# Kernel tuning notes

Hardware: AMD Instinct MI355X
Metric: run time of the kernel (lower is better)

Reference implementation:

```python
"""Hybrid decoder trunk: DEPTH layers of one parallel-head-group mixer sub-layer (Hymba-style).

Each layer: h = RMSNorm(x); a single combined input projection of h is partitioned into three
head groups, each with its own SiLU gate path:
  A) LongNet-style dilated sliding-window attention, causal, (window, dilation) in
     (128,1),(512,4),(2048,16). Every A head evaluates all three patterns with the same q/k/v and
     mixes them by their softmax denominators (log-sum-exp weights). QK-norm, NoPE.
  B) Forgetting attention (FoX): causal softmax attention with logit bias c[t]-c[s],
     c = cumsum(log sigmoid(w_f.h + b_f)). QK-norm, NoPE, 128-query blocks.
  C) Gated linear attention (GLA), chunked: S_t = diag(alpha_t) S_{t-1} + k_t^T v_t,
     o_t = q_t S_t, alpha_t = sigmoid(W2 W1 h + b)^(1/16); per-head RMS output norm.
Branch outputs times SiLU(gate) are concatenated and mapped by one output projection; residual add.
Input x: (BATCH, SEQ, D_MODEL) float32. Output: (BATCH, SEQ, D_MODEL).
"""
import jax, jax.numpy as jnp
from jax import lax
import numpy as np

D_MODEL = 2048
BATCH = 1
SEQ = 8192
DEPTH = 4

HEAD_DIM = 64
MIX_WIDTH = D_MODEL
A_WIDTH = 3 * MIX_WIDTH // 8
A_HEADS = A_WIDTH // HEAD_DIM
DILATED_BRANCHES = ((128, 1), (512, 4), (2048, 16))
BAND_BLOCK = 128
B_WIDTH = MIX_WIDTH // 4
B_HEADS = B_WIDTH // HEAD_DIM
FOX_BLOCK = 128
C_VWIDTH = MIX_WIDTH - A_WIDTH - B_WIDTH
C_HEADS = 4
C_DV = C_VWIDTH // C_HEADS
C_DK = C_DV // 2
C_KWIDTH = C_HEADS * C_DK
GATE_RANK = 16
GATE_TEMP = 16.0
GLA_CHUNK = 64
RMS_EPS = 1e-6

IN_SPLITS = (A_WIDTH, A_WIDTH, A_WIDTH, A_WIDTH,
             B_WIDTH, B_WIDTH, B_WIDTH, B_WIDTH, B_HEADS,
             C_KWIDTH, C_KWIDTH, C_VWIDTH, C_VWIDTH, GATE_RANK)
IN_WIDTH = int(sum(IN_SPLITS))
SPLIT_IDX = [int(i) for i in np.cumsum(IN_SPLITS)[:-1]]


def rms_norm(x, g):
    xf = x.astype(jnp.float32)
    y = xf * lax.rsqrt(jnp.mean(xf * xf, axis=-1, keepdims=True) + RMS_EPS)
    return (y * g.astype(jnp.float32)).astype(x.dtype)


def dilated_branch(q, k, v, window, dilation):
    """Causal dilated window attention. q,k,v: [B,S,H,hd]. Query t attends to t - j*dilation,
    j = 0..window//dilation. Returns out [B,S,H,hd] f32 and log-sum-exp [B,S,H] f32."""
    bsz, s, h, hd = q.shape
    steps = window // dilation
    L = s // dilation
    nb = -(-L // BAND_BLOCK)
    lp = nb * BAND_BLOCK

    def to_blocks(t):
        t = t.reshape(bsz, L, dilation, h, hd).transpose(0, 2, 1, 3, 4)
        t = jnp.pad(t, ((0, 0), (0, 0), (0, lp - L), (0, 0), (0, 0)))
        return t.reshape(bsz, dilation, nb, BAND_BLOCK, h, hd)

    def with_prev(t):
        prev = jnp.pad(t[:, :, :-1], ((0, 0), (0, 0), (1, 0), (0, 0), (0, 0), (0, 0)))
        return jnp.concatenate([prev, t], axis=3)

    qb = to_blocks(q)
    kb = with_prev(to_blocks(k))
    vb = with_prev(to_blocks(v))
    logits = jnp.einsum('brnqhe,brnkhe->brnhqk', qb, kb,
                        preferred_element_type=jnp.float32)
    qi = BAND_BLOCK + jnp.arange(BAND_BLOCK)
    ki = jnp.arange(2 * BAND_BLOCK)
    rel = qi[:, None] - ki[None, :]
    band = (rel >= 0) & (rel <= steps)
    key_idx = jnp.arange(nb)[:, None, None] * BAND_BLOCK - BAND_BLOCK + ki[None, None, :]
    mask = band[None] & (key_idx >= 0)
    logits = jnp.where(mask[None, None, :, None], logits, -jnp.inf)
    m = jnp.max(logits, axis=-1, keepdims=True)
    p = jnp.exp(logits - m)
    den = jnp.sum(p, axis=-1)
    out = jnp.einsum('brnhqk,brnkhe->brnqhe', p, vb.astype(jnp.float32))
    out = out / jnp.swapaxes(den, -1, -2)[..., None]
    lse = m[..., 0] + jnp.log(den)
    out = out.reshape(bsz, dilation, lp, h, hd)[:, :, :L]
    out = out.transpose(0, 2, 1, 3, 4).reshape(bsz, s, h, hd)
    lse = jnp.swapaxes(lse, -1, -2).reshape(bsz, dilation, lp, h)[:, :, :L]
    lse = lse.transpose(0, 2, 1, 3).reshape(bsz, s, h)
    return out, lse


def dilated_mixture(q, k, v):
    outs, lses = [], []
    for window, dilation in DILATED_BRANCHES:
        o, l = dilated_branch(q, k, v, window, dilation)
        outs.append(o)
        lses.append(l)
    wts = jax.nn.softmax(jnp.stack(lses), axis=0)
    return jnp.einsum('nbsh,nbshe->bshe', wts, jnp.stack(outs))


def forgetting_attention(q, k, v, log_f):
    """q,k,v: [B,S,H,hd]; log_f: [B,S,H] f32. Causal softmax with bias c[t]-c[s]."""
    bsz, s, h, hd = q.shape
    nb = s // FOX_BLOCK
    c = jnp.cumsum(log_f, axis=1)
    c_keys = jnp.swapaxes(c, 1, 2)
    qb = q.reshape(bsz, nb, FOX_BLOCK, h, hd).swapaxes(0, 1)
    cb = c.reshape(bsz, nb, FOX_BLOCK, h).swapaxes(0, 1)
    kpos = jnp.arange(s)
    vf = v.astype(jnp.float32)

    def block(args):
        qi, ci, i = args
        logits = jnp.einsum('bqhe,bkhe->bhqk', qi, k, preferred_element_type=jnp.float32)
        logits = logits + jnp.swapaxes(ci, 1, 2)[..., None] - c_keys[:, :, None, :]
        qpos = i * FOX_BLOCK + jnp.arange(FOX_BLOCK)
        logits = jnp.where(kpos[None, :] <= qpos[:, None], logits, -jnp.inf)
        p = jax.nn.softmax(logits, axis=-1)
        return jnp.einsum('bhqk,bkhe->bqhe', p, vf)

    out = lax.map(block, (qb, cb, jnp.arange(nb)))
    return out.swapaxes(0, 1).reshape(bsz, s, h, hd)


def gla_chunked(q, k, v, log_a):
    """q,k: [B,S,H,dk]; v: [B,S,H,dv]; log_a: [B,S,H,dk] f32 (<= 0). Returns [B,S,H,dv] f32."""
    bsz, s, h, dk = q.shape
    dv = v.shape[-1]
    n = s // GLA_CHUNK

    def chunks(t):
        return t.astype(jnp.float32).reshape(bsz, n, GLA_CHUNK, *t.shape[2:]).swapaxes(0, 1)

    tri = jnp.tril(jnp.ones((GLA_CHUNK, GLA_CHUNK), dtype=bool))

    def step(state, inp):
        qc, kc, vc, ac = inp
        bc = jnp.cumsum(ac, axis=1)
        diff = bc[:, :, None] - bc[:, None, :]
        decay = jnp.exp(jnp.where(tri[None, :, :, None, None], diff, -jnp.inf))
        attn = jnp.einsum('bthd,bshd,btshd->bhts', qc, kc, decay)
        o = (jnp.einsum('bhts,bshv->bthv', attn, vc)
             + jnp.einsum('bthd,bhdv->bthv', qc * jnp.exp(bc), state))
        b_last = bc[:, -1]
        new_state = (state * jnp.exp(b_last)[..., None]
                     + jnp.einsum('bshd,bshv->bhdv', kc * jnp.exp(b_last[:, None] - bc), vc))
        return new_state, o

    state0 = jnp.zeros((bsz, h, dk, dv), jnp.float32)
    _, out = lax.scan(step, state0, (chunks(q), chunks(k), chunks(v), chunks(log_a)))
    return out.swapaxes(0, 1).reshape(bsz, s, h, dv)


def hybrid_layer(x, norm_g, w_in, a_q_gain, a_k_gain, b_q_gain, b_k_gain, fox_bias,
                 gla_gate_up, gla_gate_bias, gla_out_gain, w_out):
    bsz, s, _ = x.shape
    h = rms_norm(x, norm_g)
    proj = jnp.einsum('bsd,de->bse', h, w_in)
    (aq, ak, av, az, bq, bk, bv, bz, bf, cq, ck, cv, cz, cr) = jnp.split(proj, SPLIT_IDX, axis=-1)
    scale = HEAD_DIM ** -0.5

    heads_a = lambda t: t.reshape(bsz, s, A_HEADS, HEAD_DIM)
    qa = rms_norm(heads_a(aq), a_q_gain) * scale
    ka = rms_norm(heads_a(ak), a_k_gain)
    out_a = dilated_mixture(qa, ka, heads_a(av)).reshape(bsz, s, A_WIDTH)

    heads_b = lambda t: t.reshape(bsz, s, B_HEADS, HEAD_DIM)
    qb = rms_norm(heads_b(bq), b_q_gain) * scale
    kb = rms_norm(heads_b(bk), b_k_gain)
    log_f = jax.nn.log_sigmoid(bf.astype(jnp.float32) + fox_bias.astype(jnp.float32))
    out_b = forgetting_attention(qb, kb, heads_b(bv), log_f).reshape(bsz, s, B_WIDTH)

    qc = cq.reshape(bsz, s, C_HEADS, C_DK) * (C_DK ** -0.5)
    kc = ck.reshape(bsz, s, C_HEADS, C_DK)
    vc = cv.reshape(bsz, s, C_HEADS, C_DV)
    gate_logit = jnp.einsum('bsr,rk->bsk', cr, gla_gate_up) + gla_gate_bias
    log_a = (jax.nn.log_sigmoid(gate_logit.astype(jnp.float32)) / GATE_TEMP)
    log_a = log_a.reshape(bsz, s, C_HEADS, C_DK)
    out_c = rms_norm(gla_chunked(qc, kc, vc, log_a), gla_out_gain).reshape(bsz, s, C_VWIDTH)

    mixed = jnp.concatenate([
        out_a.astype(h.dtype) * jax.nn.silu(az),
        out_b.astype(h.dtype) * jax.nn.silu(bz),
        out_c.astype(h.dtype) * jax.nn.silu(cz)], axis=-1)
    return x + jnp.einsum('bse,ed->bsd', mixed, w_out)


def setup_inputs(seed: int = 0) -> dict:
    key = jax.random.key(seed)
    ks = jax.random.split(key, 13)
    nrm = jax.random.normal
    f32 = jnp.float32
    x = nrm(ks[0], (BATCH, SEQ, D_MODEL), f32)
    norm_g = 1.0 + 0.02 * nrm(ks[1], (DEPTH, D_MODEL), f32)
    w_in = nrm(ks[2], (DEPTH, D_MODEL, IN_WIDTH), f32) * D_MODEL ** -0.5
    a_q_gain = 1.0 + 0.02 * nrm(ks[3], (DEPTH, HEAD_DIM), f32)
    a_k_gain = 1.0 + 0.02 * nrm(ks[4], (DEPTH, HEAD_DIM), f32)
    b_q_gain = 1.0 + 0.02 * nrm(ks[5], (DEPTH, HEAD_DIM), f32)
    b_k_gain = 1.0 + 0.02 * nrm(ks[6], (DEPTH, HEAD_DIM), f32)
    fox_bias = (jnp.linspace(0.0, 6.0, B_HEADS, dtype=f32)[None, :]
                + 0.1 * nrm(ks[7], (DEPTH, B_HEADS), f32))
    gla_gate_up = nrm(ks[8], (DEPTH, GATE_RANK, C_KWIDTH), f32) * GATE_RANK ** -0.5
    gla_gate_bias = 0.1 * nrm(ks[9], (DEPTH, C_KWIDTH), f32)
    gla_out_gain = 1.0 + 0.02 * nrm(ks[10], (DEPTH, C_DV), f32)
    w_out = nrm(ks[11], (DEPTH, MIX_WIDTH, D_MODEL), f32) * MIX_WIDTH ** -0.5
    return {"x": x, "norm_g": norm_g, "w_in": w_in, "a_q_gain": a_q_gain,
            "a_k_gain": a_k_gain, "b_q_gain": b_q_gain, "b_k_gain": b_k_gain,
            "fox_bias": fox_bias, "gla_gate_up": gla_gate_up, "gla_gate_bias": gla_gate_bias,
            "gla_out_gain": gla_out_gain, "w_out": w_out}


def reference(x, norm_g, w_in, a_q_gain, a_k_gain, b_q_gain, b_k_gain, fox_bias,
              gla_gate_up, gla_gate_bias, gla_out_gain, w_out):
    for layer in range(DEPTH):
        x = hybrid_layer(x, norm_g[layer], w_in[layer], a_q_gain[layer], a_k_gain[layer],
                         b_q_gain[layer], b_k_gain[layer], fox_bias[layer],
                         gla_gate_up[layer], gla_gate_bias[layer], gla_out_gain[layer],
                         w_out[layer])
    return x
```

## Files before the change

### kernel.hip

```cpp
#include <hip/hip_runtime.h>
#include <hip/hip_cooperative_groups.h>
#include <cstdio>
#include <cstdint>
namespace cg = cooperative_groups;
namespace pg8 {
#define PG8_LAS __attribute__((address_space(3)))
typedef unsigned short bf16_t;
typedef short bf16x8 __attribute__((ext_vector_type(8)));
typedef float f32x4 __attribute__((ext_vector_type(4)));
typedef unsigned u32x4 __attribute__((ext_vector_type(4)));
constexpr int BM = 256, BK = 64, HALF = 128, HTB = HALF * BK * 2  , STAGE_BYTES = 8 * HTB, NXCD = 8, WGM = 8;

__host__ __device__ __forceinline__ int lds_byte(int r, int c) { const int st = (r >> 4) * 2 + (c >> 5), rr = r & 15, cc = c & 31, ob = rr * 64 + cc * 2; return st * 1024 + (ob ^ (((ob >> 9) & 1) << 5)); }
__host__ __device__ __forceinline__ void stage_rc(int b, int& R, int& C) { const int st = b / 1024, sb = b % 1024, swz = sb ^ (((sb >> 9) & 1) << 5); R = (st >> 1) * 16 + swz / 64; C = (st & 1) * 32 + (swz % 64) / 2; }
__host__ __device__ __forceinline__ int perm32(int rho) { const int n = rho >> 4, i = rho & 15; return 8 * (i >> 2) + 4 * n + (i & 3); }

struct Unit { int pm, pn; };
struct Gemm { const bf16_t* A; const bf16_t* Bt; int M, N, K; };

struct StaticOrder {
    int nM, nN, nwg, G, c;
    __host__ __device__ void init(int M, int N, int G_, int c_) { nM = M / BM; nN = N / BM; nwg = nM * nN; G = G_; c = c_; }
    __host__ __device__ bool next(int i, Unit& u) const {
        const long L = (long)i * G + c; if (L >= nwg) return false;
// ... 129 lines not shown
#define PG8_BAR __builtin_amdgcn_s_barrier()
#define PG8_SCHED __builtin_amdgcn_sched_barrier(0)
    Unit cur, nxt; int ui = 0;
    if (!S.next(0, cur)) return;
    f32x4 acc[2][2][4][2];
#pragma unroll
    for (int a = 0; a < 2; ++a)
#pragma unroll
        for (int b = 0; b < 2; ++b)
#pragma unroll
            for (int m = 0; m < 4; ++m)
#pragma unroll
                for (int n = 0; n < 2; ++n) acc[a][b][m][n] = (f32x4){0.f, 0.f, 0.f, 0.f};
    bf16x8 At[4][2], B0[2][2], B1[2][2];
    const char* cA = (const char*)g.A + (size_t)cur.pm * tstep; const char* cB = (const char*)g.Bt + (size_t)cur.pn * tstep;
    S.a_ready(cur);
    if constexpr (SP2) {
        PG8_STAGE(PG8_SB(0, 0), cB, voffB); PG8_STAGE(PG8_SB(0, 1), cB + hstep, voffB); PG8_STAGE(PG8_SA(0, 0), cA, voffA); PG8_STAGE(PG8_SA(0, 1), cA + hstep, voffA);
        if (wr == 1) PG8_BAR;
        PG8_WAIT_V(2); PG8_BAR;
        PG8_STAGE(PG8_SB(1, 0), cB + kstep, voffB); PG8_STAGE(PG8_SA(1, 0), cA + kstep, voffA); PG8_STAGE(PG8_SB(1, 1), cB + hstep + kstep, voffB);
        PG8_WAIT_V(6); PG8_BAR;
    } else {
        PG8_STAGE(PG8_SB(0, 0), cB, voffB); PG8_STAGE(PG8_SA(0, 0), cA, voffA); PG8_STAGE(PG8_SB(0, 1), cB + hstep, voffB); PG8_STAGE(PG8_SA(0, 1), cA + hstep, voffA);
        if (wr == 1) PG8_BAR;
        PG8_WAIT_V(4); PG8_BAR;
        PG8_STAGE(PG8_SB(1, 0), cB + kstep, voffB); PG8_STAGE(PG8_SA(1, 0), cA + kstep, voffA); PG8_STAGE(PG8_SB(1, 1), cB + hstep + kstep, voffB);
        PG8_WAIT_V(6); PG8_BAR;
    }
    for (;;) {
        const bool has_next = S.next(ui + 1, nxt);
        const char* nA = has_next ? (const char*)g.A + (size_t)nxt.pm * tstep : cA; const char* nB = has_next ? (const char*)g.Bt + (size_t)nxt.pn * tstep : cB;
        for (int t = 0; t < nt; t += 2) {
            const bool last = (t == nt - 2);
            const char* a1 = cA + (size_t)(t + 1) * kstep;
            const char* a2 = last ? nA : cA + (size_t)(t + 2) * kstep; const char* b2 = last ? nB : cB + (size_t)(t + 2) * kstep;
            const char* a3 = a2 + kstep; const char* b3 = b2 + kstep;
            if (last && has_next) S.a_ready(nxt);
            if constexpr (SP2) {
            PG8_LDB(B0, 0, 0); PG8_LDB(B1, 0, 1); PG8_SCHED; PG8_LDA(At, 0, 0); PG8_STAGE(PG8_SA(1, 1), a1 + hstep, voffA);
            PG8_WAIT_V(8); PG8_WAIT_L(0); PG8_BAR; PG8_MMA(0, 0, At, B0); PG8_MMA(0, 1, At, B1); PG8_BAR; PG8_SCHED;
            PG8_LDA(At, 0, 1); PG8_STAGE(PG8_SB(0, 0), b2, voffB); PG8_STAGE(PG8_SB(0, 1), b2 + hstep, voffB); PG8_STAGE(PG8_SA(0, 0), a2, voffA);
            PG8_WAIT_V(8); PG8_WAIT_L(0); PG8_BAR; PG8_MMA(1, 0, At, B0); PG8_MMA(1, 1, At, B1); PG8_BAR; PG8_SCHED;
            PG8_LDB(B0, 1, 0); PG8_LDB(B1, 1, 1); PG8_SCHED; PG8_LDA(At, 1, 0); PG8_STAGE(PG8_SA(0, 1), a2 + hstep, voffA);
            PG8_WAIT_V(8); PG8_WAIT_L(0); PG8_BAR; PG8_MMA(0, 0, At, B0); PG8_MMA(0, 1, At, B1); PG8_BAR; PG8_SCHED;
            PG8_LDA(At, 1, 1); PG8_STAGE(PG8_SB(1, 0), b3, voffB); PG8_STAGE(PG8_SB(1, 1), b3 + hstep, voffB); PG8_STAGE(PG8_SA(1, 0), a3, voffA);
            PG8_WAIT_V(8); PG8_WAIT_L(0); PG8_BAR; PG8_MMA(1, 0, At, B0); PG8_MMA(1, 1, At, B1); PG8_BAR; PG8_SCHED;
            } else {
            PG8_LDB(B0, 0, 0); PG8_SCHED; PG8_LDA(At, 0, 0); PG8_STAGE(PG8_SA(1, 1), a1 + hstep, voffA);
            PG8_WAIT_L(8); PG8_BAR; PG8_WAIT_L(0); PG8_MMA(0, 0, At, B0); PG8_BAR; PG8_SCHED;
            PG8_LDB(B1, 0, 1); PG8_STAGE(PG8_SB(0, 0), b2, voffB);
            PG8_BAR; PG8_WAIT_L(0); PG8_MMA(0, 1, At, B1); PG8_BAR;
            PG8_LDA(At, 0, 1); PG8_STAGE(PG8_SA(0, 0), a2, voffA);
            PG8_BAR; PG8_WAIT_L(0); PG8_MMA(1, 0, At, B0); PG8_BAR; PG8_SCHED;
            PG8_STAGE(PG8_SB(0, 1), b2 + hstep, voffB);
            PG8_WAIT_V(6); PG8_BAR; PG8_MMA(1, 1, At, B1); PG8_BAR;
            PG8_LDB(B0, 1, 0); PG8_SCHED; PG8_LDA(At, 1, 0); PG8_STAGE(PG8_SA(0, 1), a2 + hstep, voffA);
            PG8_WAIT_L(8); PG8_BAR; PG8_WAIT_L(0); PG8_MMA(0, 0, At, B0); PG8_BAR; PG8_SCHED;
            PG8_LDB(B1, 1, 1); PG8_STAGE(PG8_SB(1, 0), b3, voffB);
            PG8_BAR; PG8_WAIT_L(0); PG8_MMA(0, 1, At, B1); PG8_BAR;
            PG8_LDA(At, 1, 1); PG8_STAGE(PG8_SA(1, 0), a3, voffA);
            PG8_BAR; PG8_WAIT_L(0); PG8_MMA(1, 0, At, B0); PG8_BAR; PG8_SCHED;
            PG8_STAGE(PG8_SB(1, 1), b3 + hstep, voffB);
            PG8_WAIT_V(6); PG8_BAR; PG8_MMA(1, 1, At, B1); PG8_BAR;
            }
        }
        if constexpr (ALIGN_EPI) { if (wr == 0) PG8_BAR; }
        if constexpr (!Epi::AFTER_DRAIN) { E(acc, cur, wr, wc, fr, fq); S.done(cur); }
        if (!has_next) break;
#pragma unroll
        for (int a = 0; a < 2; ++a)
#pragma unroll
            for (int b = 0; b < 2; ++b)
#pragma unroll
                for (int m = 0; m < 4; ++m)
#pragma unroll
                    for (int n = 0; n < 2; ++n) acc[a][b][m][n] = (f32x4){0.f, 0.f, 0.f, 0.f};
        cur = nxt; cA = nA; cB = nB; ++ui;
        if constexpr (ALIGN_EPI) { if (wr == 1) PG8_BAR; }
    }
    PG8_WAIT_V(0);
    if constexpr (!ALIGN_EPI) { if (wr == 0) PG8_BAR; }
    PG8_BAR;
    if constexpr (Epi::AFTER_DRAIN) { E.fused(acc, cur, wr, wc, fr, fq, lds, wid, lane); S.done(cur); }
#undef PG8_SA
#undef PG8_SB
#undef PG8_STAGE
#undef PG8_LDA
#undef PG8_LDB
#undef PG8_MMA
#undef PG8_WAIT_V
#undef PG8_WAIT_L
#undef PG8_BAR
#undef PG8_SCHED
}
}
constexpr int SEQ = 8192, DM = 2048, NLAYER = 4, INW = 7448, NPAD = 7680, PW = pg8::PROJ_W;
constexpr int C_AQ = 0, C_AK = 768, C_AV = 1536, C_AZ = 2304, C_BQ = 3072, C_BK = 3584, C_BV = 4096, C_BZ = 4608, C_CQ = 5120, C_CK = 5504, C_CV = 5888, C_CZ = 6656;
constexpr float LOG2E = 1.4426950408889634f, QSCALE = 0.125f * 1.4426950408889634f, EPS = 1e-6f;
constexpr size_t MiB = 1u << 20;
constexpr size_t WS_CTL = 0, WS_SS = 1 * MiB, WS_WTIN = 2 * MiB, WS_WTOUT = 122 * MiB, WS_XB = 154 * MiB, WS_PROJ = 186 * MiB, WS_SMALL = 302 * MiB,
                 WS_MIXED = 304 * MiB, WS_OA = 336 * MiB, WS_LA = 372 * MiB, WS_OB = 374 * MiB, WS_LB = 438 * MiB, WS_CL = 439 * MiB, WS_BT = WS_CL + 512 * 1024,
                 WS_DS = 440 * MiB, WS_ST = 476 * MiB, WS_DEC = 494 * MiB, WS_END = 496 * MiB;
constexpr int RING_BYTES = 131072, LDS_BYTES = 147456, QSLOT_OFF = RING_BYTES + 64, MISC_OFF = RING_BYTES + 256;
constexpr int P3_EXT = RING_BYTES + 1024;
constexpr int N_SCAN = 72, N_FOX = 640, N_AU = 1152, N_ITEMS = N_SCAN + N_FOX + N_AU;

typedef unsigned short bf16;
typedef short bf16x8 __attribute__((ext_vector_type(8)));
typedef short s16x4 __attribute__((ext_vector_type(4)));
typedef float f32x4 __attribute__((ext_vector_type(4)));
typedef float f32x2 __attribute__((ext_vector_type(2)));
typedef float f32x16 __attribute__((ext_vector_type(16)));
typedef unsigned u32x4 __attribute__((ext_vector_type(4)));
typedef unsigned u32x2 __attribute__((ext_vector_type(2)));
typedef __attribute__((address_space(3))) const char* lds_cptr;
#define LAS3 __attribute__((address_space(3)))

__device__ __forceinline__ float bf2f(unsigned b) { return __uint_as_float(b << 16); }
__device__ __forceinline__ unsigned pk2(float lo, float hi) { return pg8::cvt_pk_bf16(lo, hi); }
__device__ __forceinline__ float blo(unsigned w) { return __uint_as_float(w << 16); }
__device__ __forceinline__ float bhi(unsigned w) { return __uint_as_float(w & 0xffff0000u); }
__device__ __forceinline__ float logsig(float x) { return fminf(x, 0.f) - log1pf(expf(-fabsf(x))); }
__device__ __forceinline__ float silu(float x) { return x / (1.f + __expf(-x)); }
__device__ __forceinline__ s16x4 vtr(lds_cptr p) { return __builtin_bit_cast(s16x4, __builtin_amdgcn_ds_read_tr16_b64_v4i16((LAS3 s16x4*)p)); }
__device__ __forceinline__ bf16x8 frag_tr(lds_cptr img, int stride, int kbase, int m0, int lane) {
    const int i = lane & 15, g = lane >> 4;
    lds_cptr p = img + (kbase + 4 * (g >> 1) + (i >> 2)) * stride + (m0 + 16 * (g & 1) + 4 * (i & 3)) * 2;
    const s16x4 a = vtr(p), b = vtr(p + 8 * stride);
    return (bf16x8){a[0], a[1], a[2], a[3], b[0], b[1], b[2], b[3]};
}
__device__ __forceinline__ int rowidx(int reg, int hh) { return (reg & 3) + 8 * (reg >> 2) + 4 * hh; }
__device__ __forceinline__ void pack_p(const f32x16& p, bf16x8& f0, bf16x8& f1) {
    u32x4 a, b; a.x = pk2(p[0], p[1]); a.y = pk2(p[2], p[3]); a.z = pk2(p[4], p[5]); a.w = pk2(p[6], p[7]);
    b.x = pk2(p[8], p[9]); b.y = pk2(p[10], p[11]); b.z = pk2(p[12], p[13]); b.w = pk2(p[14], p[15]);
    f0 = __builtin_bit_cast(bf16x8, a); f1 = __builtin_bit_cast(bf16x8, b);
}
#define MFMA32(a, b, c) __builtin_amdgcn_mfma_f32_32x32x16_bf16((a), (b), (c), 0, 0, 0)

struct Ctx {
    const float *x, *norm_g, *w_in, *aqg, *akg, *bqg, *bkg, *fox_bias, *gate_up, *gate_bias, *out_gain, *w_out;
    float* out; unsigned char* ws;
    unsigned* ctl; unsigned long long* ss; bf16* wtin; bf16* wtout; bf16* xb; bf16* proj; float* small; bf16* mixed; bf16* oa; float* la; float* ob; float* lb; float* cl; float* bt;
    float* ds; bf16* st; float* dec;
    unsigned char* lds; int tid, lane, wave, G, bid;
};

__device__ __forceinline__ int orig_col(int np) { if (np < 5120) return np; if (np < 7424) return np + 8; if (np < 7432) return 5120 + (np - 7424); if (np < 7448) return np; return -1; }
__device__ __forceinline__ void p0_load(const float* W, int N, const float* g, int mode, int kb, int nb, int lane, f32x4 (&v)[8], float (&gs)[8]) {
    const int k0 = 64 * kb, np = 32 * nb + 4 * (lane & 7);
    const int oc = mode ? orig_col(np) : np;
#pragma unroll
    for (int i = 0; i < 8; ++i) { const int kk = 8 * i + (lane >> 3); v[i] = (f32x4){0.f, 0.f, 0.f, 0.f}; gs[i] = 1.0f;
        if (oc >= 0) { v[i] = *(const f32x4*)(W + (size_t)(k0 + kk) * N + oc); if (mode) gs[i] = g[k0 + kk]; } }
}
__device__ __forceinline__ void p0_finish(bf16* WT, int mode, int kb, int nb, int lane, float* scr, const f32x4 (&v)[8], const float (&gs)[8]) {
    const int k0 = 64 * kb, n0 = 32 * nb, c4 = 4 * (lane & 7), np = n0 + c4;
    const float cs = (mode && np >= C_CQ && np < C_CK) ? 0.10206207261596577f : 1.0f;
#pragma unroll
    for (int i = 0; i < 8; ++i) { const int kk = 8 * i + (lane >> 3); float* d = scr + kk * 33 + c4; const float sc = cs * gs[i]; d[0] = v[i].x * sc; d[1] = v[i].y * sc; d[2] = v[i].z * sc; d[3] = v[i].w * sc; }
    asm volatile("s_waitcnt lgkmcnt(0)" ::: "memory");
    const int c = lane & 7;
#pragma unroll
    for (int j = 0; j < 4; ++j) { const int n = (lane >> 3) + 8 * j; const float* s = scr + (8 * c) * 33 + n;
        u32x4 o; o.x = pk2(s[0 * 33], s[1 * 33]); o.y = pk2(s[2 * 33], s[3 * 33]); o.z = pk2(s[4 * 33], s[5 * 33]); o.w = pk2(s[6 * 33], s[7 * 33]);
        *(u32x4*)(WT + (size_t)(n0 + n) * 2048 + k0 + 8 * c) = o; }
    asm volatile("s_waitcnt lgkmcnt(0)" ::: "memory");
}
__device__ __forceinline__ void phase0(Ctx& F) {
    float* scr = (float*)(F.lds + F.wave * 16384);
    const int gw = F.bid * 8 + F.wave, NGW = F.G * 8;
    if (F.bid == 0) for (int i = F.tid; i < 16384; i += 512) F.ctl[i] = 0u;
    for (int i = F.bid * 512 + F.tid; i < 3 * SEQ; i += F.G * 512) F.ss[SEQ + i] = 0ull;
    constexpr int I_IN = 32 * 233, I_OUT = 32 * 64, I_L = I_IN + I_OUT, I_ALL = NLAYER * I_L;
#define P0_DECODE(it_, W_, N_, WT_, g_, mode_, kb_, nb_) do { const int l_ = (it_) / I_L; int r_ = (it_) % I_L; \
        if (r_ < I_IN) { W_ = F.w_in + (size_t)l_ * DM * INW; N_ = INW; WT_ = F.wtin + (size_t)l_ * NPAD * DM; g_ = F.norm_g + l_ * DM; mode_ = 1; kb_ = r_ / 233; nb_ = r_ % 233; } \
        else { r_ -= I_IN; W_ = F.w_out + (size_t)l_ * DM * DM; N_ = DM; WT_ = F.wtout + (size_t)l_ * DM * DM; g_ = F.norm_g; mode_ = 0; kb_ = r_ / 64; nb_ = r_ % 64; } } while (0)
    { f32x4 va[8], vb[8]; float ga[8], gb[8];
      const float* W = nullptr; const float* g = nullptr; bf16* WT = nullptr; int N = 0, mode = 0, kb = 0, nb = 0;
      int it = gw;
      if (it < I_ALL) { P0_DECODE(it, W, N, WT, g, mode, kb, nb); p0_load(W, N, g, mode, kb, nb, F.lane, va, ga); }
      while (it < I_ALL) { const int nit = it + NGW;
          const float* W2 = nullptr; const float* g2 = nullptr; bf16* WT2 = nullptr; int N2 = 0, mode2 = 0, kb2 = 0, nb2 = 0;
          if (nit < I_ALL) { P0_DECODE(nit, W2, N2, WT2, g2, mode2, kb2, nb2); p0_load(W2, N2, g2, mode2, kb2, nb2, F.lane, vb, gb); }
          p0_finish(WT, mode, kb, nb, F.lane, scr, va, ga);
#pragma unroll
          for (int i = 0; i < 8; ++i) { va[i] = vb[i]; ga[i] = gb[i]; }
          it = nit; WT = WT2; mode = mode2; kb = kb2; nb = nb2; } }
#undef P0_DECODE
    for (int m = gw; m < SEQ; m += NGW) {
        const f32x4* xr = (const f32x4*)(F.x + (size_t)m * DM) + F.lane; float s = 0.f; u32x2* o8 = (u32x2*)(F.xb + (size_t)m * DM) + F.lane;
#pragma unroll
        for (int j = 0; j < 8; ++j) { const f32x4 v = xr[64 * j]; s += (v.x * v.x + v.y * v.y) + (v.z * v.z + v.w * v.w); u32x2 w; w.x = pk2(v.x, v.y); w.y = pk2(v.z, v.w); o8[64 * j] = w; }
#pragma unroll
        for (int o = 1; o < 64; o <<= 1) s += __shfl_xor(s, o);
        if (F.lane == 0) F.ss[m] = (unsigned long long)(s * 1048576.0f + 0.5f);
    }
}

__device__ __forceinline__ void phase2(Ctx& F, int l) {
    { const int gw = F.bid * 8 + F.wave, NGW = F.G * 8;
      for (int wi = gw; wi < 512; wi += NGW) { const int blk = wi >> 3, h = wi & 7, t = blk * 128 + 2 * F.lane; const float fb = F.fox_bias[l * 8 + h];
        const float l0 = logsig(F.small[(size_t)t * 32 + h] + fb), l1 = logsig(F.small[(size_t)(t + 1) * 32 + h] + fb);
        float s = l0 + l1;
#pragma unroll
        for (int o = 1; o < 64; o <<= 1) { const float y = __shfl_up(s, o); if (F.lane >= o) s += y; }
        const float ex = s - (l0 + l1); F.cl[t * 8 + h] = ex + l0; F.cl[(t + 1) * 8 + h] = s; if (F.lane == 63) F.bt[blk * 8 + h] = s; } }
    { float* CR = (float*)F.lds;
      float* GT = (float*)(F.lds + 4096);
      unsigned char* KH = F.lds + 8192;
      unsigned char* VV = F.lds + 8192 + 13312;
      const float* gup = F.gate_up + (size_t)l * 16 * 384; const float* gbs = F.gate_bias + l * 384;
      for (int u = F.bid; u < 512; u += F.G) { const int h = u & 3, n = u >> 2, t0 = n * 64;
        if (F.tid < 256) *(f32x4*)(CR + F.tid * 4) = *(const f32x4*)(F.small + (size_t)(t0 + (F.tid >> 2)) * 32 + 8 + 4 * (F.tid & 3));
        { u32x4 vv[3];
#pragma unroll
          for (int i = 0; i < 3; ++i) { const int e = F.tid + 512 * i, row = e / 24, ch = e % 24; vv[i] = *(const u32x4*)(F.proj + (size_t)(t0 + row) * PW + C_CV + h * 192 + ch * 8); }
          asm volatile("" : "+v"(vv[0]), "+v"(vv[1]), "+v"(vv[2]));
#pragma unroll
          for (int i = 0; i < 3; ++i) { const int e = F.tid + 512 * i, row = e / 24, ch = e % 24; *(u32x4*)(VV + row * 400 + ch * 16) = vv[i]; } }
        __syncthreads();
        const int d = F.tid % 96, tg = F.tid / 96;
        float bc[16];
        if (F.tid < 384) { float g[16];
#pragma unroll
            for (int r = 0; r < 16; ++r) g[r] = gup[r * 384 + h * 96 + d];
            const float gb = gbs[h * 96 + d]; float run = 0.f;
#pragma unroll
            for (int i = 0; i < 16; ++i) { const float* cr = CR + (16 * tg + i) * 16; float a = gb;
#pragma unroll
                for (int r4 = 0; r4 < 4; ++r4) { const f32x4 c = *(const f32x4*)(cr + 4 * r4); a += c.x * g[4 * r4] + c.y * g[4 * r4 + 1] + c.z * g[4 * r4 + 2] + c.w * g[4 * r4 + 3]; }
                const float ls = fminf(a, 0.f) - __logf(1.f + __expf(-fabsf(a)));
                run += ls * (1.f / 16.f); bc[i] = run; }
            GT[tg * 96 + d] = run; }
        __syncthreads();
        if (F.tid < 384) { const float g0 = GT[d], g1 = GT[96 + d], g2 = GT[192 + d], g3 = GT[288 + d];
            const float pre = (tg > 0 ? g0 : 0.f) + (tg > 1 ? g1 : 0.f) + (tg > 2 ? g2 : 0.f);
            const float bm = g0 + g1, bl = (g0 + g1) + (g2 + g3);
            bf16* qp = F.proj + (size_t)(t0 + 16 * tg) * PW + C_CQ + h * 96 + d; bf16* kp = F.proj + (size_t)(t0 + 16 * tg) * PW + C_CK + h * 96 + d;
            float qv[16], kv[16]; unsigned qr[16], kr[16];
#pragma unroll
            for (int i = 0; i < 16; ++i) { qr[i] = qp[(size_t)i * PW]; kr[i] = kp[(size_t)i * PW]; }
#pragma unroll
            for (int i = 0; i < 16; i += 4) { asm volatile("" : "+v"(qr[i]), "+v"(qr[i + 1]), "+v"(qr[i + 2]), "+v"(qr[i + 3])); asm volatile("" : "+v"(kr[i]), "+v"(kr[i + 1]), "+v"(kr[i + 2]), "+v"(kr[i + 3])); }
#pragma unroll
            for (int i = 0; i < 16; ++i) { qv[i] = bf2f(qr[i]); kv[i] = bf2f(kr[i]); }
#pragma unroll
            for (int i = 0; i < 16; ++i) { const float b = bc[i] + pre; const float eq = __expf(b - bm), ek = __expf(bm - b), eh = __expf(bl - b);
                qp[(size_t)i * PW] = (bf16)(pk2(qv[i] * eq, 0.f) & 0xffffu); kp[(size_t)i * PW] = (bf16)(pk2(kv[i] * ek, 0.f) & 0xffffu);
                *(bf16*)(KH + (16 * tg + i) * 208 + d * 2) = (bf16)(pk2(kv[i] * eh, 0.f) & 0xffffu); }
            if (tg == 0) { F.dec[(n * 4 + h) * 96 + d] = __expf(bl); F.dec[49152 + (n * 4 + h) * 96 + d] = __expf(bm); } }
        __syncthreads();
        for (int id = F.wave; id < 18; id += 8) { const int vt = id / 3, dt = id % 3; f32x16 acc = {};
#pragma unroll
            for (int s = 0; s < 4; ++s) { const bf16x8 a = frag_tr((lds_cptr)VV, 400, 16 * s, 32 * vt, F.lane), b = frag_tr((lds_cptr)KH, 208, 16 * s, 32 * dt, F.lane); acc = MFMA32(a, b, acc); }
            float* dst = F.ds + ((size_t)(n * 4 + h) * 192 + 32 * vt) * 96 + 32 * dt + (F.lane & 31);
#pragma unroll
            for (int r = 0; r < 16; ++r) dst[(size_t)rowidx(r, F.lane >> 5) * 96] = acc[r]; }
        __syncthreads(); } }
}
__device__ __forceinline__ float softmax_ref2(const float* gq, const float* gk) {
    float mq = 0.f, mk = 0.f;
    for (int i = 0; i < 64; ++i) { mq = fmaxf(mq, fabsf(gq[i])); mk = fmaxf(mk, fabsf(gk[i])); }
    return 8.25f * mq * mk * LOG2E;
}
__device__ __forceinline__ void scan_item(Ctx& F, int si) {
    const int p = si * 512 + F.tid, d = 2 * (p % 48), v = (p / 48) % 192, h = p / (48 * 192);
    float s0 = 0.f, s1 = 0.f;
    for (int nb = 0; nb < 128; nb += 8) { f32x2 dd[8], a[8], em[8];
#pragma unroll
        for (int j = 0; j < 8; ++j) { const int n = nb + j; const size_t idx = ((size_t)(n * 4 + h) * 192 + v) * 96 + d; const int di = (n * 4 + h) * 96 + d;
            dd[j] = *(const f32x2*)(F.ds + idx); a[j] = *(const f32x2*)(F.dec + di); em[j] = *(const f32x2*)(F.dec + 49152 + di); }
#pragma unroll
        for (int j = 0; j < 8; j += 4) { asm volatile("" : "+v"(dd[j]), "+v"(dd[j + 1]), "+v"(dd[j + 2]), "+v"(dd[j + 3])); asm volatile("" : "+v"(a[j]), "+v"(a[j + 1]), "+v"(a[j + 2]), "+v"(a[j + 3])); asm volatile("" : "+v"(em[j]), "+v"(em[j + 1]), "+v"(em[j + 2]), "+v"(em[j + 3])); }
#pragma unroll
        for (int j = 0; j < 8; ++j) { const int n = nb + j; const size_t idx = ((size_t)(n * 4 + h) * 192 + v) * 96 + d;
            *(unsigned*)(F.st + idx) = pk2(em[j].x * s0, em[j].y * s1);
            s0 = a[j].x * s0 + dd[j].x; s1 = a[j].y * s1 + dd[j].y; } }
}
#define PIN4(a, b, c, d) asm volatile("" : "+v"(a), "+v"(b), "+v"(c), "+v"(d))
#define SBAR0() __builtin_amdgcn_sched_barrier(0)
template <int KSTR, int VSTR>
__device__ __forceinline__ void attn_sub(const unsigned char* Kt, const unsigned char* Vt, int key_row0, const bf16x8 (&qf)[4], f32x16 S, f32x16 (&o)[2], float& lsum, int lane,
                                         bool use_mask, int lo, int hi_) {
    const int r = lane & 31, hh = lane >> 5;
    bf16x8 kf[4];
#pragma unroll
    for (int s = 0; s < 4; ++s) kf[s] = *(const bf16x8*)(Kt + (key_row0 + r) * KSTR + (16 * s + 8 * hh) * 2);
    bf16x8 vf[2][2];
#pragma unroll
    for (int dt = 0; dt < 2; ++dt) { vf[dt][0] = frag_tr((lds_cptr)Vt, VSTR, key_row0, 32 * dt, lane); vf[dt][1] = frag_tr((lds_cptr)Vt, VSTR, key_row0 + 16, 32 * dt, lane); }
    PIN4(kf[0], kf[1], kf[2], kf[3]);
#pragma unroll
    for (int s = 0; s < 4; ++s) S = MFMA32(kf[s], qf[s], S);
    if (use_mask) {
#pragma unroll
        for (int g = 0; g < 16; ++g) { const int k = rowidx(g, hh); if (k < lo || k > hi_) S[g] = -INFINITY; } }
    float acc = 0.f;
#pragma unroll
    for (int g = 0; g < 16; ++g) { S[g] = __builtin_amdgcn_exp2f(S[g]); acc += S[g]; }
    lsum += acc;
    bf16x8 p0, p1; pack_p(S, p0, p1);
    PIN4(vf[0][0], vf[0][1], vf[1][0], vf[1][1]);
#pragma unroll
    for (int dt = 0; dt < 2; ++dt) { o[dt] = MFMA32(vf[dt][0], p0, o[dt]); o[dt] = MFMA32(vf[dt][1], p1, o[dt]); }
}
template <int NSUB, int KSTR, int VSTR>
__device__ __forceinline__ void attn_multi(const unsigned char* Kt, const unsigned char* Vt, int key_row0, const bf16x8 (&qf)[4], f32x16 (&S)[NSUB], f32x16 (&o)[2], float& lsum, int lane) {
    const int r = lane & 31, hh = lane >> 5;
    bf16x8 kf[NSUB][4];
#pragma unroll
    for (int u = 0; u < NSUB; ++u)
#pragma unroll
        for (int s = 0; s < 4; ++s) kf[u][s] = *(const bf16x8*)(Kt + (key_row0 + 32 * u + r) * KSTR + (16 * s + 8 * hh) * 2);
#pragma unroll
    for (int u = 0; u < NSUB; ++u) PIN4(kf[u][0], kf[u][1], kf[u][2], kf[u][3]);
#pragma unroll
    for (int s = 0; s < 4; ++s)
#pragma unroll
        for (int u = 0; u < NSUB; ++u) S[u] = MFMA32(kf[u][s], qf[s], S[u]);
#pragma unroll
    for (int u = 0; u < NSUB; ++u) {
        bf16x8 vf[2][2];
#pragma unroll
        for (int dt = 0; dt < 2; ++dt) { vf[dt][0] = frag_tr((lds_cptr)Vt, VSTR, key_row0 + 32 * u, 32 * dt, lane); vf[dt][1] = frag_tr((lds_cptr)Vt, VSTR, key_row0 + 32 * u + 16, 32 * dt, lane); }
        SBAR0();
        float acc = 0.f;
#pragma unroll
        for (int g = 0; g < 16; ++g) { S[u][g] = __builtin_amdgcn_exp2f(S[u][g]); acc += S[u][g]; }
        lsum += acc;
        bf16x8 p0, p1; pack_p(S[u], p0, p1);
        PIN4(vf[0][0], vf[0][1], vf[1][0], vf[1][1]);
#pragma unroll
        for (int dt = 0; dt < 2; ++dt) { o[dt] = MFMA32(vf[dt][0], p0, o[dt]); o[dt] = MFMA32(vf[dt][1], p1, o[dt]); } }
}
__device__ __forceinline__ void fox_unit(Ctx& F, int l, int h, int qb, int seg) {
    constexpr int KS = 144, VS = 192, BUFB = 128 * KS, BUFV = 128 * VS;
    unsigned char* KT = F.lds; unsigned char* VT = F.lds + 2 * BUFB; float* CS = (float*)(F.lds + 2 * BUFB + 2 * BUFV);
    const float* PEX = (const float*)(F.lds + P3_EXT) + h * 64;
    const int r = F.lane & 31, hh = F.lane >> 5, w = F.wave, t0 = 256 * qb, NT = 2 * qb + 2;
    const int kfirst = __builtin_amdgcn_readfirstlane(((const int*)(F.lds + P3_EXT + 2048))[h * 32 + qb]);
    const int nuse = (NT - kfirst + 15) >> 4;
// ... 196 lines not shown
#pragma unroll
            for (int g = 0; g < 16; ++g) sq += acc[g] * acc[g];
            O[vt] = acc; }
        u32x2 zw[3][4]; f32x4 gg[3][4];
#pragma unroll
        for (int vt = 0; vt < 3; ++vt)
#pragma unroll
            for (int i = 0; i < 4; ++i) { const int v = 32 * (vh * 3 + vt) + 8 * i + 4 * hh;
                zw[vt][i] = *(const u32x2*)(F.proj + (size_t)(t0 + tq) * PW + C_CZ + h * 192 + v); gg[vt][i] = *(const f32x4*)(gain + v); }
        sq += __shfl_xor(sq, 32);
        if (hh == 0) SSQ[(ui * 2 + vh) * 64 + tq] = sq;
        __syncthreads();
        const float rs = rsqrtf((SSQ[(ui * 2) * 64 + tq] + SSQ[(ui * 2 + 1) * 64 + tq]) * (1.f / 192.f) + EPS);
#pragma unroll
        for (int vt = 0; vt < 3; ++vt) { PIN4(zw[vt][0], zw[vt][1], zw[vt][2], zw[vt][3]);
#pragma unroll
            for (int i = 0; i < 4; ++i) { const int v = 32 * (vh * 3 + vt) + 8 * i + 4 * hh; const u32x2 z = zw[vt][i]; const f32x4 g4 = gg[vt][i];
                const float y0 = O[vt][4 * i] * rs * g4.x * silu(blo(z.x)), y1 = O[vt][4 * i + 1] * rs * g4.y * silu(bhi(z.x)), y2 = O[vt][4 * i + 2] * rs * g4.z * silu(blo(z.y)), y3 = O[vt][4 * i + 3] * rs * g4.w * silu(bhi(z.y));
                u32x2 ov; ov.x = pk2(y0, y1); ov.y = pk2(y2, y3); *(u32x2*)(F.mixed + (size_t)(t0 + tq) * DM + 1280 + h * 192 + v) = ov; } }
        __syncthreads();
    }
    const int NT = F.G * 512, gt = F.bid * 512 + F.tid;
    for (int idx0 = gt; idx0 < SEQ * 96; idx0 += 2 * NT) {
        u32x4 wv[2][3], zw[2]; float la[2][3]; int tt[2], cc[2]; bool ok[2];
#pragma unroll
        for (int j = 0; j < 2; ++j) { const int idx = idx0 + j * NT; ok[j] = idx < SEQ * 96; const int id2 = ok[j] ? idx : gt; const int t = id2 / 96, c = (id2 % 96) * 8, a = c >> 6; tt[j] = t; cc[j] = c;
#pragma unroll
            for (int n = 0; n < 3; ++n) { wv[j][n] = *(const u32x4*)(F.oa + ((size_t)n * SEQ + t) * 768 + c); la[j][n] = F.la[((size_t)n * SEQ + t) * 12 + a]; }
            zw[j] = *(const u32x4*)(F.proj + (size_t)t * PW + C_AZ + c); }
        PIN4(wv[0][0], wv[0][1], wv[0][2], zw[0]); PIN4(wv[1][0], wv[1][1], wv[1][2], zw[1]);
#pragma unroll
        for (int j = 0; j < 2; ++j) { float o[8] = {0.f, 0.f, 0.f, 0.f, 0.f, 0.f, 0.f, 0.f};
#pragma unroll
            for (int n = 0; n < 3; ++n) { const u32x4 x = wv[j][n]; o[0] += blo(x.x); o[1] += bhi(x.x); o[2] += blo(x.y); o[3] += bhi(x.y); o[4] += blo(x.z); o[5] += bhi(x.z); o[6] += blo(x.w); o[7] += bhi(x.w); }
            const float il = 1.f / ((la[j][0] + la[j][1]) + la[j][2]); const u32x4 z = zw[j];
            u32x4 ov; ov.x = pk2(o[0] * il * silu(blo(z.x)), o[1] * il * silu(bhi(z.x))); ov.y = pk2(o[2] * il * silu(blo(z.y)), o[3] * il * silu(bhi(z.y)));
            ov.z = pk2(o[4] * il * silu(blo(z.z)), o[5] * il * silu(bhi(z.z))); ov.w = pk2(o[6] * il * silu(blo(z.w)), o[7] * il * silu(bhi(z.w)));
            if (ok[j]) *(u32x4*)(F.mixed + (size_t)tt[j] * DM + cc[j]) = ov; } }
    for (int idx0 = gt; idx0 < SEQ * 64; idx0 += 2 * NT) {
        f32x4 a0[2][4], a1[2][4]; float lv[2][4]; u32x4 zw[2]; int tt[2], cc[2], ns[2]; bool ok[2];
#pragma unroll
        for (int j = 0; j < 2; ++j) { const int idx = idx0 + j * NT; ok[j] = idx < SEQ * 64; const int id2 = ok[j] ? idx : gt; const int t = id2 / 64, c = (id2 % 64) * 8, h = c >> 6; tt[j] = t; cc[j] = c;
            ns[j] = (2 * (t >> 8) + 2 - (int)F.ctl[8192 + h * 32 + (t >> 8)] + 15) >> 4;
#pragma unroll
            for (int sg = 0; sg < 4; ++sg) { a0[j][sg] = (f32x4){0.f, 0.f, 0.f, 0.f}; a1[j][sg] = (f32x4){0.f, 0.f, 0.f, 0.f}; lv[j][sg] = 0.f;
                if (sg < ns[j]) { const float* p = F.ob + ((size_t)sg * SEQ + t) * 512 + c; a0[j][sg] = *(const f32x4*)p; a1[j][sg] = *(const f32x4*)(p + 4); lv[j][sg] = F.lb[((size_t)sg * SEQ + t) * 8 + h]; } }
            zw[j] = *(const u32x4*)(F.proj + (size_t)t * PW + C_BZ + c); }
#pragma unroll
        for (int j = 0; j < 2; ++j) { const f32x4 o0 = (a0[j][0] + a0[j][1]) + (a0[j][2] + a0[j][3]), o1 = (a1[j][0] + a1[j][1]) + (a1[j][2] + a1[j][3]);
            const float il = 1.f / ((lv[j][0] + lv[j][1]) + (lv[j][2] + lv[j][3])); const u32x4 z = zw[j];
            u32x4 ov; ov.x = pk2(o0.x * il * silu(blo(z.x)), o0.y * il * silu(bhi(z.x))); ov.y = pk2(o0.z * il * silu(blo(z.y)), o0.w * il * silu(bhi(z.y)));
            ov.z = pk2(o1.x * il * silu(blo(z.z)), o1.y * il * silu(bhi(z.z))); ov.w = pk2(o1.z * il * silu(blo(z.w)), o1.w * il * silu(bhi(z.w)));
            if (ok[j]) *(u32x4*)(F.mixed + (size_t)tt[j] * DM + 768 + cc[j]) = ov; } }
}

#define LAS __attribute__((address_space(3)))
#define XB_TMO      128
#define XB_XCNT(j)  (256  + 64 * (j))
#define XB_XSUB(j)  (1280 + 64 * (j))
#define XB_XGEN(j)  (2304 + 64 * (j))
#define XB_TOP      3328
#define XB_TOPGEN   3392
#define XCD_BAR_WORDS 3456
#define XB_SPIN_CAP (1u << 18)

__device__ __forceinline__ unsigned xb_ld(unsigned* p)              { return __hip_atomic_load(p, __ATOMIC_RELAXED, __HIP_MEMORY_SCOPE_AGENT); }
__device__ __forceinline__ unsigned xb_add(unsigned* p, unsigned v) { return __hip_atomic_fetch_add(p, v, __ATOMIC_RELAXED, __HIP_MEMORY_SCOPE_AGENT); }
__device__ __forceinline__ unsigned xb_xcc_id() { return (unsigned)__builtin_amdgcn_s_getreg((3 << 11) | 20) & 0xFu; }
#define XB_SPIN(cond, bar) do { unsigned _sp = 0; while (cond) { __builtin_amdgcn_s_sleep(1); \
    if ((++_sp & 255u) == 0u) { if (xb_ld(&(bar)[XB_TMO])) break; if (_sp > XB_SPIN_CAP) { atomicAdd(&(bar)[XB_TMO], 1u); break; } } } } while (0)

struct XcdBarrier {
    unsigned* bar; unsigned x;
    volatile LAS unsigned* st;
};

__device__ __forceinline__ XcdBarrier xcd_barrier_post(unsigned* bar, volatile LAS unsigned* st) {
    XcdBarrier b; b.bar = bar; b.x = xb_xcc_id(); b.st = st;
    if (threadIdx.x == 0) (void)xb_add(&bar[XB_XCNT(b.x)], 1u);
    return b;
}
__device__ __forceinline__ void xcd_barrier_complete(unsigned* bar, unsigned x, unsigned& nloc, unsigned& nx) {
    const unsigned G = gridDim.x * gridDim.y * gridDim.z;
    unsigned sum, cnt, mine, sp = 0u;
    for (;;) {
        sum = 0u; cnt = 0u; mine = 0u;
#pragma unroll
        for (unsigned j = 0; j < 16; ++j) { const unsigned c = xb_ld(&bar[XB_XCNT(j)]); sum += c; cnt += (c > 0u) ? 1u : 0u; mine = (j == x) ? c : mine; }
        if (sum == G) break;
        __builtin_amdgcn_s_sleep(1);
        if ((++sp & 255u) == 0u) { if (xb_ld(&bar[XB_TMO])) break; if (sp > XB_SPIN_CAP) { atomicAdd(&bar[XB_TMO], 1u); break; } }
    }
    nloc = mine > 0u ? mine : 1u; nx = cnt > 0u ? cnt : 1u;
}

__device__ __forceinline__ void xcd_barrier(const XcdBarrier& b) {
    asm volatile("s_waitcnt vmcnt(0)" ::: "memory");
    __syncthreads();
    if (threadIdx.x == 0) {
        unsigned* bar = b.bar;
        __builtin_amdgcn_s_waitcnt(0);
        unsigned nloc = b.st[0], nx = b.st[1];
        if (nloc == 0u) { xcd_barrier_complete(bar, b.x, nloc, nx); b.st[0] = nloc; b.st[1] = nx; }
        const unsigned old = xb_add(&bar[XB_XSUB(b.x)], 1u);
        const unsigned gen = old / nloc;
        if (old + 1u == (gen + 1u) * nloc) {
            __builtin_amdgcn_fence(__ATOMIC_RELEASE, "agent");
            asm volatile("s_waitcnt vmcnt(0)" ::: "memory");
            const unsigned og = xb_add(&bar[XB_TOP], 1u);
            const unsigned tg = og / nx;
            if (og + 1u == (tg + 1u) * nx) xb_add(&bar[XB_TOPGEN], 1u);
            else XB_SPIN(xb_ld(&bar[XB_TOPGEN]) == tg, bar);
            __builtin_amdgcn_fence(__ATOMIC_ACQUIRE, "agent");
            xb_add(&bar[XB_XGEN(b.x)], 1u);
            asm volatile("s_waitcnt vmcnt(0)" ::: "memory");
        } else {
            XB_SPIN(xb_ld(&bar[XB_XGEN(b.x)]) == gen, bar);
            __builtin_amdgcn_fence(__ATOMIC_ACQUIRE, "agent");
            asm volatile("s_waitcnt vmcnt(0)" ::: "memory");
        }
    }
    __syncthreads();
}

struct Args { const float* in[12]; float* out; unsigned char* ws; int ph_lo, ph_hi; };
constexpr int N_PHASES = 1 + 5 * NLAYER;
__global__ void __launch_bounds__(512, 2) mega_fwd(Args args) {
    extern __shared__ __attribute__((aligned(16))) unsigned char lds[];
    Ctx F;
#define BUILD() do { const Args* ap_ = &args; \
    F.x = ap_->in[0]; F.norm_g = ap_->in[1]; F.w_in = ap_->in[2]; F.aqg = ap_->in[3]; F.akg = ap_->in[4]; F.bqg = ap_->in[5]; F.bkg = ap_->in[6]; \
    F.fox_bias = ap_->in[7]; F.gate_up = ap_->in[8]; F.gate_bias = ap_->in[9]; F.out_gain = ap_->in[10]; F.w_out = ap_->in[11]; \
    F.out = ap_->out; unsigned char* ws = ap_->ws; F.ws = ws; \
    F.ctl = (unsigned*)(ws + WS_CTL); F.ss = (unsigned long long*)(ws + WS_SS); F.wtin = (bf16*)(ws + WS_WTIN); F.wtout = (bf16*)(ws + WS_WTOUT); F.xb = (bf16*)(ws + WS_XB); \
    F.proj = (bf16*)(ws + WS_PROJ); F.small = (float*)(ws + WS_SMALL); F.mixed = (bf16*)(ws + WS_MIXED); F.oa = (bf16*)(ws + WS_OA); F.la = (float*)(ws + WS_LA); \
    F.ob = (float*)(ws + WS_OB); F.lb = (float*)(ws + WS_LB); F.cl = (float*)(ws + WS_CL); F.bt = (float*)(ws + WS_BT); F.ds = (float*)(ws + WS_DS); F.st = (bf16*)(ws + WS_ST); F.dec = (float*)(ws + WS_DEC); \
    F.lds = lds; F.G = gridDim.x; F.bid = blockIdx.x; \
    int t_ = threadIdx.x; asm volatile("" : "+v"(t_)); F.tid = t_; F.lane = t_ & 63; F.wave = __builtin_amdgcn_readfirstlane(t_ >> 6); } while (0)
    BUILD();
    cg::grid_group grid = cg::this_grid();
    if (threadIdx.x < 8) ((volatile LAS unsigned*)((LAS unsigned char*)lds + MISC_OFF))[threadIdx.x] = 0u;
    __syncthreads();
    XcdBarrier bar; bar.bar = (unsigned*)(F.ws + WS_CTL) + 4096; bar.x = 0; bar.st = (volatile LAS unsigned*)((LAS unsigned char*)lds + MISC_OFF);
    const int lo = args.ph_lo, hi = args.ph_hi;
#define IN(k) (lo <= (k) && (k) < hi)
#define RELAUNDER() do { int t_ = threadIdx.x; asm volatile("" : "+v"(t_)); F.tid = t_; F.lane = t_ & 63; F.wave = __builtin_amdgcn_readfirstlane(t_ >> 6); } while (0)
#define SEAM(k) do { if (IN(k) && IN((k) + 1)) { if ((k) == 0) grid.sync(); else xcd_barrier(bar); } } while (0)
    if (IN(0)) { BUILD(); phase0(F); }
    SEAM(0);
    bar = xcd_barrier_post(bar.bar, bar.st);
    for (int l = 0; l < NLAYER; ++l) { const int pb = 1 + 5 * l;
        if (IN(pb)) { BUILD(); pg8::Gemm g{F.xb, F.wtin + (size_t)l * NPAD * DM, SEQ, NPAD, DM}; pg8::StaticOrder S; S.init(SEQ, NPAD, F.G, F.bid);
            pg8::EpiProj E{F.proj, F.small, F.ss + l * SEQ, (float*)(lds + RING_BYTES + 1024), F.aqg + l * 64, F.akg + l * 64, F.bqg + l * 64, F.bkg + l * 64};
            pg8::gemm_phase<pg8::EpiProj, pg8::StaticOrder, true, true>((PG8_LAS unsigned char*)lds, g, S, E); __syncthreads(); }
        SEAM(pb);
        if (IN(pb + 1)) { BUILD(); phase2(F, l); }
        SEAM(pb + 1);
        if (IN(pb + 2)) { BUILD(); phase3(F, l); }
        SEAM(pb + 2);
        if (IN(pb + 3)) { BUILD(); phase4(F, l); }
        SEAM(pb + 3);
        if (IN(pb + 4)) { BUILD(); pg8::Gemm g{F.mixed, F.wtout + (size_t)l * DM * DM, SEQ, DM, DM}; pg8::StaticOrder S; S.init(SEQ, DM, F.G, F.bid);
            const bool last = (l == NLAYER - 1);
            pg8::EpiOut E{l == 0 ? F.x : F.out, F.out, last ? nullptr : F.xb, last ? nullptr : F.ss + (l + 1) * SEQ};
            pg8::gemm_phase<pg8::EpiOut, pg8::StaticOrder, true, true>((PG8_LAS unsigned char*)lds, g, S, E); __syncthreads(); }
        SEAM(pb + 4);
    }
#undef IN
#undef SEAM
}

#ifndef MK_ONE_LAUNCH
#define MK_ONE_LAUNCH 1
#endif
extern "C" void kernel_launch(void* const* d_in, const int* in_sizes, int n_in, void* d_out, int out_size, void* d_ws, size_t ws_size, hipStream_t stream) {
    static int grid = 0;
    if (grid == 0) {
        int dev = 0, cus = 0, per_cu = 0;
        hipGetDevice(&dev); hipDeviceGetAttribute(&cus, hipDeviceAttributeMultiprocessorCount, dev);
        hipFuncSetAttribute((const void*)mega_fwd, hipFuncAttributeMaxDynamicSharedMemorySize, LDS_BYTES);
        hipOccupancyMaxActiveBlocksPerMultiprocessor(&per_cu, mega_fwd, 512, LDS_BYTES);
        grid = cus * per_cu; if (grid <= 0) grid = 256;
        if (ws_size < WS_END) { fprintf(stderr, "workspace too small: %zu < %zu\n", ws_size, (size_t)WS_END); }
    }
    Args a{}; for (int i = 0; i < 12; ++i) a.in[i] = (const float*)d_in[i]; a.out = (float*)d_out; a.ws = (unsigned char*)d_ws;
#if MK_ONE_LAUNCH
    a.ph_lo = 0; a.ph_hi = N_PHASES; void* kargs[] = {&a};
    hipError_t e = hipLaunchCooperativeKernel((const void*)mega_fwd, dim3(grid), dim3(512), kargs, LDS_BYTES, stream);
    if (e != hipSuccess) fprintf(stderr, "cooperative launch failed: %s (grid %d)\n", hipGetErrorString(e), grid);
#else
    for (int p = 0; p < N_PHASES; ++p) { a.ph_lo = p; a.ph_hi = p + 1; hipLaunchKernelGGL(mega_fwd, dim3(grid), dim3(512), LDS_BYTES, stream, a); }
#endif
}
```

Before: 2.032 ms.

## Defer later layers' weight conversion into idle blocks of projection GEMM

Only layer 0's weights are now converted to bf16 in the initial phase. Each later layer's input and output projection weights are converted after the previous layer's input-projection GEMM, by blocks 192-255. Those blocks appear to receive fewer GEMM tiles, so the work should fill their idle tail instead of lengthening the startup phase. The weight conversion loads and stores are also marked nontemporal to reduce cache pollution. The path only runs when the grid has exactly 256 blocks, and it adds work to the GEMM phase that could lengthen it if those blocks are not actually idle.

```diff
diff --git a/kernel.hip b/kernel.hip
--- a/kernel.hip
+++ b/kernel.hip
@@ -305,7 +305,7 @@
     const int oc = mode ? orig_col(np) : np;
 #pragma unroll
     for (int i = 0; i < 8; ++i) { const int kk = 8 * i + (lane >> 3); v[i] = (f32x4){0.f, 0.f, 0.f, 0.f}; gs[i] = 1.0f;
-        if (oc >= 0) { v[i] = *(const f32x4*)(W + (size_t)(k0 + kk) * N + oc); if (mode) gs[i] = g[k0 + kk]; } }
+        if (oc >= 0) { v[i] = __builtin_nontemporal_load((const f32x4*)(W + (size_t)(k0 + kk) * N + oc)); if (mode) gs[i] = g[k0 + kk]; } }
 }
 __device__ __forceinline__ void p0_finish(bf16* WT, int mode, int kb, int nb, int lane, float* scr, const f32x4 (&v)[8], const float (&gs)[8]) {
     const int k0 = 64 * kb, n0 = 32 * nb, c4 = 4 * (lane & 7), np = n0 + c4;
@@ -317,30 +317,36 @@
 #pragma unroll
     for (int j = 0; j < 4; ++j) { const int n = (lane >> 3) + 8 * j; const float* s = scr + (8 * c) * 33 + n;
         u32x4 o; o.x = pk2(s[0 * 33], s[1 * 33]); o.y = pk2(s[2 * 33], s[3 * 33]); o.z = pk2(s[4 * 33], s[5 * 33]); o.w = pk2(s[6 * 33], s[7 * 33]);
-        *(u32x4*)(WT + (size_t)(n0 + n) * 2048 + k0 + 8 * c) = o; }
+        __builtin_nontemporal_store(o, (u32x4*)(WT + (size_t)(n0 + n) * 2048 + k0 + 8 * c)); }
     asm volatile("s_waitcnt lgkmcnt(0)" ::: "memory");
 }
+constexpr int P0_I_IN = 32 * 233, P0_I_OUT = 32 * 64, P0_I_L = P0_I_IN + P0_I_OUT, P0_EARLY = P0_I_L;
+__device__ __forceinline__ void convert_items(Ctx& F, int it_lo, int it_hi, int gw, int NGW) {
+    float* scr = (float*)(F.lds + F.wave * 16384);
+#define P0_DECODE(it_, W_, N_, WT_, g_, mode_, kb_, nb_) do { const int l_ = (it_) / P0_I_L; int r_ = (it_) % P0_I_L; \
+        if (r_ < P0_I_IN) { W_ = F.w_in + (size_t)l_ * DM * INW; N_ = INW; WT_ = F.wtin + (size_t)l_ * NPAD * DM; g_ = F.norm_g + l_ * DM; mode_ = 1; kb_ = r_ / 233; nb_ = r_ % 233; } \
+        else { r_ -= P0_I_IN; W_ = F.w_out + (size_t)l_ * DM * DM; N_ = DM; WT_ = F.wtout + (size_t)l_ * DM * DM; g_ = F.norm_g; mode_ = 0; kb_ = r_ / 64; nb_ = r_ % 64; } } while (0)
+    f32x4 va[8], vb[8]; float ga[8], gb[8];
+    const float* W = nullptr; const float* g = nullptr; bf16* WT = nullptr; int N = 0, mode = 0, kb = 0, nb = 0;
+    int it = it_lo + gw;
+    if (it < it_hi) { P0_DECODE(it, W, N, WT, g, mode, kb, nb); p0_load(W, N, g, mode, kb, nb, F.lane, va, ga); }
+    while (it < it_hi) { const int nit = it + NGW;
+        const float* W2 = nullptr; const float* g2 = nullptr; bf16* WT2 = nullptr; int N2 = 0, mode2 = 0, kb2 = 0, nb2 = 0;
+        if (nit < it_hi) { P0_DECODE(nit, W2, N2, WT2, g2, mode2, kb2, nb2); p0_load(W2, N2, g2, mode2, kb2, nb2, F.lane, vb, gb); }
+        p0_finish(WT, mode, kb, nb, F.lane, scr, va, ga);
+#pragma unroll
+        for (int i = 0; i < 8; ++i) { va[i] = vb[i]; ga[i] = gb[i]; }
+        it = nit; WT = WT2; mode = mode2; kb = kb2; nb = nb2; }
+#undef P0_DECODE
+}
 __device__ __forceinline__ void phase0(Ctx& F) {
-    float* scr = (float*)(F.lds + F.wave * 16384);
     const int gw = F.bid * 8 + F.wave, NGW = F.G * 8;
     if (F.bid == 0) for (int i = F.tid; i < 16384; i += 512) F.ctl[i] = 0u;
     for (int i = F.bid * 512 + F.tid; i < 3 * SEQ; i += F.G * 512) F.ss[SEQ + i] = 0ull;
-    constexpr int I_IN = 32 * 233, I_OUT = 32 * 64, I_L = I_IN + I_OUT, I_ALL = NLAYER * I_L;
-#define P0_DECODE(it_, W_, N_, WT_, g_, mode_, kb_, nb_) do { const int l_ = (it_) / I_L; int r_ = (it_) % I_L; \
-        if (r_ < I_IN) { W_ = F.w_in + (size_t)l_ * DM * INW; N_ = INW; WT_ = F.wtin + (size_t)l_ * NPAD * DM; g_ = F.norm_g + l_ * DM; mode_ = 1; kb_ = r_ / 233; nb_ = r_ % 233; } \
-        else { r_ -= I_IN; W_ = F.w_out + (size_t)l_ * DM * DM; N_ = DM; WT_ = F.wtout + (size_t)l_ * DM * DM; g_ = F.norm_g; mode_ = 0; kb_ = r_ / 64; nb_ = r_ % 64; } } while (0)
-    { f32x4 va[8], vb[8]; float ga[8], gb[8];
-      const float* W = nullptr; const float* g = nullptr; bf16* WT = nullptr; int N = 0, mode = 0, kb = 0, nb = 0;
-      int it = gw;
-      if (it < I_ALL) { P0_DECODE(it, W, N, WT, g, mode, kb, nb); p0_load(W, N, g, mode, kb, nb, F.lane, va, ga); }
-      while (it < I_ALL) { const int nit = it + NGW;
-          const float* W2 = nullptr; const float* g2 = nullptr; bf16* WT2 = nullptr; int N2 = 0, mode2 = 0, kb2 = 0, nb2 = 0;
-          if (nit < I_ALL) { P0_DECODE(nit, W2, N2, WT2, g2, mode2, kb2, nb2); p0_load(W2, N2, g2, mode2, kb2, nb2, F.lane, vb, gb); }
-          p0_finish(WT, mode, kb, nb, F.lane, scr, va, ga);
-#pragma unroll
-          for (int i = 0; i < 8; ++i) { va[i] = vb[i]; ga[i] = gb[i]; }
-          it = nit; WT = WT2; mode = mode2; kb = kb2; nb = nb2; } }
-#undef P0_DECODE
+    if (F.G == 256) { convert_items(F, 0, P0_I_L, gw, NGW);
+#pragma unroll 1
+        for (int l2 = 1; l2 < NLAYER; ++l2) convert_items(F, l2 * P0_I_L + P0_EARLY, (l2 + 1) * P0_I_L, gw, NGW); }
+    else convert_items(F, 0, NLAYER * P0_I_L, gw, NGW);
     for (int m = gw; m < SEQ; m += NGW) {
         const f32x4* xr = (const f32x4*)(F.x + (size_t)m * DM) + F.lane; float s = 0.f; u32x2* o8 = (u32x2*)(F.xb + (size_t)m * DM) + F.lane;
 #pragma unroll
@@ -843,7 +849,8 @@
     for (int l = 0; l < NLAYER; ++l) { const int pb = 1 + 5 * l;
         if (IN(pb)) { BUILD(); pg8::Gemm g{F.xb, F.wtin + (size_t)l * NPAD * DM, SEQ, NPAD, DM}; pg8::StaticOrder S; S.init(SEQ, NPAD, F.G, F.bid);
             pg8::EpiProj E{F.proj, F.small, F.ss + l * SEQ, (float*)(lds + RING_BYTES + 1024), F.aqg + l * 64, F.akg + l * 64, F.bqg + l * 64, F.bkg + l * 64};
-            pg8::gemm_phase<pg8::EpiProj, pg8::StaticOrder, true, true>((PG8_LAS unsigned char*)lds, g, S, E); __syncthreads(); }
+            pg8::gemm_phase<pg8::EpiProj, pg8::StaticOrder, true, true>((PG8_LAS unsigned char*)lds, g, S, E); __syncthreads();
+            if (F.G == 256 && F.bid >= 192 && l + 1 < NLAYER) { BUILD(); convert_items(F, (l + 1) * P0_I_L, (l + 1) * P0_I_L + P0_EARLY, (F.bid - 192) * 8 + F.wave, 64 * 8); __syncthreads(); } }
         SEAM(pb);
         if (IN(pb + 1)) { BUILD(); phase2(F, l); }
         SEAM(pb + 1);
```

After: 2.031 ms. No clear change (-0.1%).
